# Optimization experiments

Hardware: AMD Instinct MI355X
Metric: run time of the kernel (lower is better)

## Reference

```python
import math
import jax, jax.numpy as jnp
from jax import lax


D_MODEL = 1024
BATCH = 16
SEQ = 2048
DEPTH = 2
DEC_BATCH = 8
DEC_SEQ = 8192

D_PLE = 256
RW_HEADS = 8
RW_HEAD_DIM = 64
RW_WIDTH = RW_HEADS * RW_HEAD_DIM
W_LORA = 64
A_LORA = 64
RW_CONV_COLS = 3 * RW_WIDTH + 2 * W_LORA + A_LORA
DA_HEADS = 4
DA_QK_DIM = 64
DA_V_DIM = 2 * DA_QK_DIM
DA_WIDTH = DA_HEADS * DA_V_DIM
MIX_WIDTH = RW_WIDTH + DA_WIDTH
IN_COLS = RW_CONV_COLS + RW_WIDTH + 4 * DA_WIDTH
CONV_WIDTH = 3
Q_BLOCK = 128
NORM_EPS = 1e-6
LN_X_EPS = 64e-5
KK_EPS = 1e-12
ALIBI_MAX_BIAS = 8.0


def rmsnorm(x, g, eps=NORM_EPS):
    xf = x.astype(jnp.float32)
    y = xf * lax.rsqrt(jnp.mean(xf * xf, axis=-1, keepdims=True) + eps)
    return (y * g.astype(jnp.float32)).astype(x.dtype)


def centred_conv(x, w, b):
    pad = CONV_WIDTH // 2
    S = x.shape[1]
    xp = jnp.pad(x, ((0, 0), (pad, pad), (0, 0)))
    out = b
    for i in range(CONV_WIDTH):
        out = out + xp[:, i:i + S] * w[i]
    return out


def both_dirs(t):
    tm = jnp.moveaxis(t, 1, 0)
    return jnp.stack([tm, tm[::-1]], axis=1)


def rwkv7_mixer(c, w0, w_up, a0, a_up, k_k, k_a, r_k, ln_g, ln_b):
    f32 = jnp.float32
    B, S, _ = c.shape
    H, N = RW_HEADS, RW_HEAD_DIM
    o = 3 * RW_WIDTH
    r = c[..., :RW_WIDTH].astype(f32).reshape(B, S, H, N)
    k = c[..., RW_WIDTH:2 * RW_WIDTH].astype(f32).reshape(B, S, H, N)
    v = c[..., 2 * RW_WIDTH:o].astype(f32).reshape(B, S, H, N)
    zw = c[..., o:o + 2 * W_LORA].astype(f32).reshape(B, S, 2, W_LORA)
    za = c[..., o + 2 * W_LORA:].astype(f32)
    w_logit = w0.astype(f32) + jnp.einsum('bsdr,drc->bsdc', jnp.tanh(zw), w_up.astype(f32))
    decay = jnp.exp(-jnp.exp(-jax.nn.softplus(-w_logit) - 0.5)).reshape(B, S, 2, H, N)
    a = jax.nn.sigmoid(a0.astype(f32) + za @ a_up.astype(f32)).reshape(B, S, H, N)
    kk = k * k_k.astype(f32).reshape(H, N)
    kk = kk * lax.rsqrt(jnp.sum(kk * kk, axis=-1, keepdims=True) + KK_EPS)
    k = k * (1.0 + (a - 1.0) * k_a.astype(f32).reshape(H, N))
    dtm = jnp.moveaxis(decay, 1, 0)
    w_s = jnp.stack([dtm[:, :, 0], dtm[::-1, :, 1]], axis=1)
    xs = (both_dirs(r), w_s, both_dirs(k), both_dirs(v), both_dirs(-kk), both_dirs(kk * a))

    def step(state, inp):
        r_t, w_t, k_t, v_t, a_t, b_t = inp
        sa = jnp.einsum('dbhij,dbhj->dbhi', state, a_t)
        state = (state * w_t[..., None, :] + sa[..., :, None] * b_t[..., None, :]
                 + v_t[..., :, None] * k_t[..., None, :])
        y_t = jnp.einsum('dbhij,dbhj->dbhi', state, r_t)
        return state, y_t

    state0 = jnp.zeros((2, B, H, N, N), f32)
    _, ys = lax.scan(step, state0, xs)
    y = jnp.moveaxis(ys[:, 0] + ys[::-1, 1], 0, 1)
    mu = jnp.mean(y, axis=-1, keepdims=True)
    var = jnp.mean(jnp.square(y - mu), axis=-1, keepdims=True)
    y = ((y - mu) * lax.rsqrt(var + LN_X_EPS) * ln_g.astype(f32).reshape(H, N)
         + ln_b.astype(f32).reshape(H, N))
    bonus = jnp.sum(r * k * r_k.astype(f32), axis=-1, keepdims=True) * v
    return (y + bonus).reshape(B, S, RW_WIDTH)


def diff_attention_mixer(q, k, v, q_norm, k_norm, lam_vec, subln, lam_init):
    f32 = jnp.float32
    B, S, _ = q.shape
    H, d, dv = DA_HEADS, DA_QK_DIM, DA_V_DIM
    q = rmsnorm(q.reshape(B, S, H, 2, d), q_norm) * (d ** -0.5)
    k = rmsnorm(k.reshape(B, S, H, 2, d), k_norm)
    v = v.reshape(B, S, H, dv)
    lv = lam_vec.astype(f32)
    lam = jnp.exp(jnp.sum(lv[0] * lv[1])) - jnp.exp(jnp.sum(lv[2] * lv[3])) + lam_init
    slopes = 2.0 ** (-ALIBI_MAX_BIAS * jnp.arange(1, H + 1, dtype=f32) / H)
    nb = S // Q_BLOCK
    q_blocks = jnp.moveaxis(q.reshape(B, nb, Q_BLOCK, H, 2, d), 1, 0)
    starts = jnp.arange(nb, dtype=jnp.int32) * Q_BLOCK
    kpos = jnp.arange(S, dtype=jnp.int32)

    def attend(args):
        qb, q0 = args
        s = jnp.einsum('bqhmd,bkhmd->bhmqk', qb, k, preferred_element_type=f32)
        qpos = q0 + jnp.arange(Q_BLOCK, dtype=jnp.int32)
        dist = jnp.abs(qpos[:, None] - kpos[None, :]).astype(f32)
        s = s - slopes[None, :, None, None, None] * dist
        pr = jax.nn.softmax(s, axis=-1)
        att = pr[:, :, 0] - lam * pr[:, :, 1]
        return jnp.einsum('bhqk,bkhe->bqhe', att.astype(v.dtype), v)

    o = lax.map(attend, (q_blocks, starts))
    o = jnp.moveaxis(o, 0, 1).reshape(B, S, H, dv)
    o = rmsnorm(o, subln) * (1.0 - lam_init)
    return o.reshape(B, S, DA_WIDTH)


def hybrid_layer(h, p_i, lam_init, prm):
    u = rmsnorm(h, prm['norm_pre'])
    proj = u @ prm['w_in']
    o0 = RW_CONV_COLS
    o1 = o0 + RW_WIDTH
    o2 = o1 + DA_WIDTH
    o3 = o2 + DA_WIDTH
    o4 = o3 + DA_WIDTH
    c = centred_conv(proj[..., :o0], prm['rw_conv_w'], prm['rw_conv_b'])
    y_rw = rwkv7_mixer(c, prm['rw_w0'], prm['rw_w_up'], prm['rw_a0'], prm['rw_a_up'],
                       prm['rw_k_k'], prm['rw_k_a'], prm['rw_r_k'], prm['rw_ln_g'], prm['rw_ln_b'])
    y_rw = y_rw.astype(h.dtype) * jax.nn.silu(proj[..., o0:o1])
    y_da = diff_attention_mixer(proj[..., o1:o2], proj[..., o2:o3], proj[..., o3:o4],
                                prm['da_q_norm'], prm['da_k_norm'], prm['da_lambda'],
                                prm['da_subln'], lam_init)
    y_da = y_da.astype(h.dtype) * jax.nn.silu(proj[..., o4:])
    h = h + jnp.concatenate([y_rw, y_da], axis=-1) @ prm['w_out']
    e = rmsnorm(p_i @ prm['ple_proj'], prm['ple_norm'])
    gate = jax.nn.sigmoid(h @ prm['ple_gate_w'] + prm['ple_gate_b'])
    return h + gate * e


def run_trunk(x, p, params):
    h = x
    for i in range(DEPTH):
        prm = {name: arr[i] for name, arr in params.items()}
        lam_init = 0.8 - 0.6 * math.exp(-0.3 * i)
        h = hybrid_layer(h, p[i], lam_init, prm)
    return h


def setup_inputs(seed: int = 0) -> dict:
    key = jax.random.key(seed)
    ks = jax.random.split(key, 32)
    f32 = jnp.float32

    def nrm(k, shape, s):
        return s * jax.random.normal(k, shape, f32)

    return {
        'x_prompt': nrm(ks[0], (BATCH, SEQ, D_MODEL), 1.0),
        'x_sample': nrm(ks[1], (DEC_BATCH, DEC_SEQ, D_MODEL), 1.0),
        'p_prompt': nrm(ks[2], (DEPTH, BATCH, SEQ, D_PLE), 1.0),
        'p_sample': nrm(ks[3], (DEPTH, DEC_BATCH, DEC_SEQ, D_PLE), 1.0),
        'norm_pre': 1.0 + nrm(ks[4], (DEPTH, D_MODEL), 0.05),
        'w_in': nrm(ks[5], (DEPTH, D_MODEL, IN_COLS), D_MODEL ** -0.5),
        'w_out': nrm(ks[6], (DEPTH, MIX_WIDTH, D_MODEL), MIX_WIDTH ** -0.5),
        'rw_conv_w': jnp.array([0.25, 1.0, 0.25], f32)[None, :, None]
                     + nrm(ks[7], (DEPTH, CONV_WIDTH, RW_CONV_COLS), 0.05),
        'rw_conv_b': nrm(ks[8], (DEPTH, RW_CONV_COLS), 0.01),
        'rw_w0': nrm(ks[9], (DEPTH, 2, RW_WIDTH), 1.0) - 0.5,
        'rw_w_up': nrm(ks[10], (DEPTH, 2, W_LORA, RW_WIDTH), 0.5 * W_LORA ** -0.5),
        'rw_a0': nrm(ks[11], (DEPTH, RW_WIDTH), 0.1),
        'rw_a_up': nrm(ks[12], (DEPTH, A_LORA, RW_WIDTH), 0.5 * A_LORA ** -0.5),
        'rw_k_k': 0.85 + nrm(ks[13], (DEPTH, RW_WIDTH), 0.05),
        'rw_k_a': 1.0 + nrm(ks[14], (DEPTH, RW_WIDTH), 0.05),
        'rw_r_k': nrm(ks[15], (DEPTH, RW_HEADS, RW_HEAD_DIM), 0.1),
        'rw_ln_g': 1.0 + nrm(ks[16], (DEPTH, RW_WIDTH), 0.05),
        'rw_ln_b': nrm(ks[17], (DEPTH, RW_WIDTH), 0.01),
        'da_q_norm': 1.0 + nrm(ks[18], (DEPTH, 2, DA_QK_DIM), 0.05),
        'da_k_norm': 1.0 + nrm(ks[19], (DEPTH, 2, DA_QK_DIM), 0.05),
        'da_lambda': nrm(ks[20], (DEPTH, 4, DA_QK_DIM), 0.1),
        'da_subln': 1.0 + nrm(ks[21], (DEPTH, DA_V_DIM), 0.05),
        'ple_proj': nrm(ks[22], (DEPTH, D_PLE, D_MODEL), D_PLE ** -0.5),
        'ple_norm': 1.0 + nrm(ks[23], (DEPTH, D_MODEL), 0.05),
        'ple_gate_w': nrm(ks[24], (DEPTH, D_MODEL, D_MODEL), D_MODEL ** -0.5),
        'ple_gate_b': nrm(ks[25], (DEPTH, D_MODEL), 0.01),
    }


def reference(x_prompt, x_sample, p_prompt, p_sample, norm_pre, w_in, w_out,
              rw_conv_w, rw_conv_b, rw_w0, rw_w_up, rw_a0, rw_a_up, rw_k_k, rw_k_a, rw_r_k,
              rw_ln_g, rw_ln_b, da_q_norm, da_k_norm, da_lambda, da_subln,
              ple_proj, ple_norm, ple_gate_w, ple_gate_b):
    params = dict(norm_pre=norm_pre, w_in=w_in, w_out=w_out,
                  rw_conv_w=rw_conv_w, rw_conv_b=rw_conv_b, rw_w0=rw_w0, rw_w_up=rw_w_up,
                  rw_a0=rw_a0, rw_a_up=rw_a_up, rw_k_k=rw_k_k, rw_k_a=rw_k_a, rw_r_k=rw_r_k,
                  rw_ln_g=rw_ln_g, rw_ln_b=rw_ln_b, da_q_norm=da_q_norm, da_k_norm=da_k_norm,
                  da_lambda=da_lambda, da_subln=da_subln, ple_proj=ple_proj, ple_norm=ple_norm,
                  ple_gate_w=ple_gate_w, ple_gate_b=ple_gate_b)
    y_prompt = run_trunk(x_prompt, p_prompt, params)
    y_sample = run_trunk(x_sample, p_sample, params)
    return (y_prompt, y_sample)
```

## Files before the change

### kernel.hip

```cpp
#include <hip/hip_runtime.h>
#include <hip/hip_cooperative_groups.h>
#include <cstdio>
namespace cg = cooperative_groups;

#define DI __device__ __forceinline__
typedef __attribute__((ext_vector_type(8))) short bf16x8;
typedef __attribute__((ext_vector_type(16))) float f32x16;
typedef __attribute__((ext_vector_type(4))) float f32x4;
typedef __attribute__((ext_vector_type(2))) float f32x2;
typedef __attribute__((ext_vector_type(4))) unsigned u32x4;
typedef __attribute__((ext_vector_type(2))) unsigned u32x2;
typedef unsigned short bf16_t;
#define MFMA(a, b, c) __builtin_amdgcn_mfma_f32_32x32x16_bf16((a), (b), (c), 0, 0, 0)

constexpr int DM = 1024;
constexpr int NP = 16 * 2048;
constexpr int NS = 8 * 8192;
constexpr int NTOK = NP + NS;
constexpr int DPLE = 256;
constexpr int IN_COLS = 4288;
constexpr int NIN = 4352;
constexpr int CRW = 1792;
constexpr int GS = NS;
constexpr float LOG2E = 1.4426950408889634f;
// ... 22 lines not shown
  f32x2 v = {a, b};
  bf2 r = __builtin_convertvector(v, bf2);
  return __builtin_bit_cast(unsigned, r);
}
DI bf16_t f2bf(float a) { return (bf16_t)(pack2(a, 0.f) & 0xffffu); }
DI float bf2f(unsigned short u) { return __uint_as_float(((unsigned)u) << 16); }
DI float bflo(unsigned u) { return __uint_as_float(u << 16); }
DI float bfhi(unsigned u) { return __uint_as_float(u & 0xffff0000u); }
template <int CTRL> DI float dppf(float x) {
  return __int_as_float(__builtin_amdgcn_update_dpp(0, __float_as_int(x), CTRL, 0xF, 0xF, true));
}
DI float red4(float x) { x += dppf<0xB1>(x); x += dppf<0x4E>(x); return x; }
DI float red8(float x) { x = red4(x); x += dppf<0x141>(x); return x; }
DI float red32(float x) {
  x += __shfl_xor(x, 1); x += __shfl_xor(x, 2); x += __shfl_xor(x, 4); x += __shfl_xor(x, 8); x += __shfl_xor(x, 16);
  return x;
}
DI float sigmoidf_(float x) { return __builtin_amdgcn_rcpf(1.f + __expf(-x)); }
DI float siluf_(float x) { return x * __builtin_amdgcn_rcpf(1.f + __expf(-x)); }
DI float tanhf_(float x) { return 1.f - 2.f * __builtin_amdgcn_rcpf(1.f + __expf(2.f * x)); }
DI int opq(int x) { asm volatile("" : "+v"(x)); return x; }
DI int opqs(int x) { asm volatile("" : "+s"(x)); return x; }
DI int crow(int i, int h) { return (i & 3) + 8 * (i >> 2) + 4 * h; }

DI void transpose_convert(const float* __restrict__ src, int K, int N, bf16_t* __restrict__ dst, int Nd, int mode,
                          const float* __restrict__ rowscale, float* lds) {
  const int tid = opq(threadIdx.x);
  const int tk = K >> 6, tn = Nd >> 6;
  for (int t = blockIdx.x; t < tk * tn; t += gridDim.x) {
    const int k0 = (t % tk) << 6, n0 = (t / tk) << 6;
    int sn0 = n0;
    if (mode == 1) sn0 = (n0 < 1728) ? n0 : (n0 < 1792 ? -1 : n0 - 64);
    __syncthreads();
#pragma unroll
    for (int it = 0; it < 2; ++it) {
      const int kk = (tid >> 4) + 32 * it, n4 = (tid & 15) * 4;
      f32x4 v = {0.f, 0.f, 0.f, 0.f};
      if (sn0 >= 0) v = *(const f32x4*)(src + (size_t)(k0 + kk) * N + sn0 + n4);
      const float sc = rowscale ? rowscale[k0 + kk] : 1.f;
      lds[kk * 65 + n4 + 0] = v[0] * sc; lds[kk * 65 + n4 + 1] = v[1] * sc;
      lds[kk * 65 + n4 + 2] = v[2] * sc; lds[kk * 65 + n4 + 3] = v[3] * sc;
    }
    __syncthreads();
    const int nn = tid >> 3, k8 = (tid & 7) * 8;
    u32x4 o;
    o[0] = pack2(lds[(k8 + 0) * 65 + nn], lds[(k8 + 1) * 65 + nn]);
    o[1] = pack2(lds[(k8 + 2) * 65 + nn], lds[(k8 + 3) * 65 + nn]);
    o[2] = pack2(lds[(k8 + 4) * 65 + nn], lds[(k8 + 5) * 65 + nn]);
    o[3] = pack2(lds[(k8 + 6) * 65 + nn], lds[(k8 + 7) * 65 + nn]);
    *(u32x4*)(dst + (size_t)(n0 + nn) * K + k0 + k8) = o;
  }
}

DI void phase_weights(const Params& P, char* lds) {
  float* l = (float*)lds;
  for (int L = 0; L < 2; ++L) {
    transpose_convert(P.w_in + (size_t)L * DM * IN_COLS, DM, IN_COLS, P.WIN + (size_t)L * NIN * DM, NIN, 1, P.norm_pre + L * DM, l);
    transpose_convert(P.w_out + (size_t)L * DM * DM, DM, DM, P.WOUT + (size_t)L * DM * DM, DM, 0, nullptr, l);
    transpose_convert(P.ple_proj + (size_t)L * DPLE * DM, DPLE, DM, P.WPLE + (size_t)L * DM * DPLE, DM, 0, nullptr, l);
    transpose_convert(P.gate_w + (size_t)L * DM * DM, DM, DM, P.WGATE + (size_t)L * DM * DM, DM, 0, nullptr, l);
    for (int d = 0; d < 2; ++d)
      transpose_convert(P.w_up + (size_t)(L * 2 + d) * 64 * 512, 64, 512, P.WUPT + (size_t)(L * 2 + d) * 512 * 64, 512, 0, nullptr, l);
    transpose_convert(P.a_up + (size_t)L * 64 * 512, 64, 512, P.AUPT + (size_t)L * 512 * 64, 512, 0, nullptr, l);
  }
  if (blockIdx.x == 0 && threadIdx.x < 128) {
    const int L = threadIdx.x >> 6, lane = threadIdx.x & 63;
    const float* lv = P.lam_vec + L * 256;
    float s01 = lv[lane] * lv[64 + lane], s23 = lv[128 + lane] * lv[192 + lane];
    float mq = fmaxf(fabsf(P.q_norm[L * 128 + lane]), fabsf(P.q_norm[L * 128 + 64 + lane]));
    float mk = fmaxf(fabsf(P.k_norm[L * 128 + lane]), fabsf(P.k_norm[L * 128 + 64 + lane]));
    for (int o = 32; o >= 1; o >>= 1) {
      s01 += __shfl_xor(s01, o); s23 += __shfl_xor(s23, o);
      mq = fmaxf(mq, __shfl_xor(mq, o)); mk = fmaxf(mk, __shfl_xor(mk, o));
    }
    if (lane == 0) {
      const float lam_init = 0.8f - 0.6f * expf(-0.3f * (float)L);
      P.consts[L * 4 + 0] = expf(s01) - expf(s23) + lam_init;
      P.consts[L * 4 + 1] = 8.25f * mq * mk * LOG2E;
      P.consts[L * 4 + 2] = lam_init;
    }
  }
}

DI void phase_prep(const Params& P, int L) {
  const float* h0 = L == 0 ? P.x_prompt : P.out;
  const float* h1 = L == 0 ? P.x_sample : P.out + (size_t)NP * DM;
  const float* p0 = P.p_prompt + (size_t)L * NP * DPLE;
  const float* p1 = P.p_sample + (size_t)L * NS * DPLE;
  const int tidp = opq(threadIdx.x);
  const int lane = tidp & 63;
  const int gw = blockIdx.x * (NTHREADS / 64) + (tidp >> 6), nw = gridDim.x * (NTHREADS / 64);
  for (int tok = gw; tok < NTOK; tok += nw) {
    const float* hr = tok < NP ? h0 + (size_t)tok * DM : h1 + (size_t)(tok - NP) * DM;
    float ss = 0.f;
#pragma unroll
    for (int i = 0; i < 4; ++i) {
      f32x4 v = *(const f32x4*)(hr + i * 256 + lane * 4);
      ss += v[0] * v[0] + v[1] * v[1] + v[2] * v[2] + v[3] * v[3];
      u32x2 o = {pack2(v[0], v[1]), pack2(v[2], v[3])};
      *(u32x2*)(P.X + (size_t)tok * DM + i * 256 + lane * 4) = o;
    }
    for (int o = 32; o >= 1; o >>= 1) ss += __shfl_xor(ss, o);
    if (lane == 0) P.RS[tok] = rsqrtf(ss * (1.f / DM) + 1e-6f);
    const float* pr = tok < NP ? p0 + (size_t)tok * DPLE : p1 + (size_t)(tok - NP) * DPLE;
    f32x4 v = *(const f32x4*)(pr + lane * 4);
    u32x2 o = {pack2(v[0], v[1]), pack2(v[2], v[3])};
    *(u32x2*)(P.PB + (size_t)tok * DPLE + lane * 4) = o;
  }
}

constexpr int GSTR = 144;
constexpr int GA_BYTES = 256 * GSTR;
constexpr int GSTAGE = 2 * GA_BYTES;

DI void gemm_mainloop(const bf16_t* __restrict__ A, int lda, const bf16_t* __restrict__ Bw, int ldb, int K,
                      int m0, int n0, char* lds, f32x16 (&acc)[2][4]) {
  const int tid = opq(threadIdx.x), lane = tid & 63, w = tid >> 6, hh = lane >> 5, r = lane & 31;
  const int wm = w >> 1, wn = w & 1;
#pragma unroll
  for (int mi = 0; mi < 2; ++mi)
#pragma unroll
    for (int ni = 0; ni < 4; ++ni)
#pragma unroll
      for (int i = 0; i < 16; ++i) acc[mi][ni][i] = 0.f;
  const int lrow = tid >> 3, lkc = tid & 7;
  const bf16_t* ap = A + (size_t)(m0 + lrow) * lda + lkc * 8;
  const bf16_t* bp = Bw + (size_t)(n0 + lrow) * ldb + lkc * 8;
  const int nk = K >> 6;
  u32x4 ra[4], rb[4];
#pragma unroll
  for (int i = 0; i < 4; ++i) {
    ra[i] = *(const u32x4*)(ap + (size_t)(64 * i) * lda);
    rb[i] = *(const u32x4*)(bp + (size_t)(64 * i) * ldb);
  }
  __syncthreads();
#pragma unroll
  for (int i = 0; i < 4; ++i) {
    *(u32x4*)(lds + (lrow + 64 * i) * GSTR + lkc * 16) = ra[i];
    *(u32x4*)(lds + GA_BYTES + (lrow + 64 * i) * GSTR + lkc * 16) = rb[i];
  }
  __syncthreads();
  for (int kt = 0; kt < nk; ++kt) {
    const bool more = kt + 1 < nk;
    if (more) {
#pragma unroll
      for (int i = 0; i < 4; ++i) {
        ra[i] = *(const u32x4*)(ap + (size_t)(64 * i) * lda + (kt + 1) * 64);
        rb[i] = *(const u32x4*)(bp + (size_t)(64 * i) * ldb + (kt + 1) * 64);
      }
    }
    __builtin_amdgcn_sched_barrier(0);
    const char* sa = lds + (kt & 1) * GSTAGE + (wm * 64 + r) * GSTR + hh * 16;
    const char* sb = lds + (kt & 1) * GSTAGE + GA_BYTES + (wn * 128 + r) * GSTR + hh * 16;
#pragma unroll
    for (int ks = 0; ks < 4; ++ks) {
      bf16x8 fa[2], fb[4];
#pragma unroll
      for (int mi = 0; mi < 2; ++mi) fa[mi] = *(const bf16x8*)(sa + mi * 32 * GSTR + ks * 32);
#pragma unroll
      for (int ni = 0; ni < 4; ++ni) fb[ni] = *(const bf16x8*)(sb + ni * 32 * GSTR + ks * 32);
#pragma unroll
      for (int mi = 0; mi < 2; ++mi)
#pragma unroll
        for (int ni = 0; ni < 4; ++ni) acc[mi][ni] = MFMA(fb[ni], fa[mi], acc[mi][ni]);
    }
    if (more) {
      char* d = lds + ((kt + 1) & 1) * GSTAGE;
#pragma unroll
      for (int i = 0; i < 4; ++i) {
        *(u32x4*)(d + (lrow + 64 * i) * GSTR + lkc * 16) = ra[i];
        *(u32x4*)(d + GA_BYTES + (lrow + 64 * i) * GSTR + lkc * 16) = rb[i];
      }
    }
    __syncthreads();
  }
}

DI bool xcd_tile(int rd, int nM, int nN, int& mt, int& nt) {
  const int xcd = blockIdx.x & 7, j = blockIdx.x >> 3;
  const int u = (rd * 8 + xcd) * 32 + j;
  if (u >= nM * nN) return false;
  const int band = u / (8 * nN), rem = u % (8 * nN);
  nt = rem >> 3; mt = band * 8 + (rem & 7);
  return true;
}

DI void phase_inproj(const Params& P, int L, const Group& G, char* lds) {
  const int tid = opq(threadIdx.x), lane = tid & 63, w = tid >> 6, hh = lane >> 5, r = lane & 31;
  const int wm = w >> 1, wn = w & 1;
  const int nmt = G.ntok >> 8, ntile = nmt * 17;
  const bf16_t* A = P.X + (size_t)G.tok0 * DM;
  const bf16_t* Bw = P.WIN + (size_t)L * NIN * DM;
  for (int rd = 0; rd * 256 < ntile; ++rd) {
    int mt, nt;
    if (!xcd_tile(rd, nmt, 17, mt, nt)) continue;
    const int m0 = mt << 8, n0 = nt << 8;
    f32x16 acc[2][4];
    gemm_mainloop(A, DM, Bw, DM, DM, m0, n0, lds, acc);
    const int colw = n0 + wn * 128 + 4 * hh;
    if (nt < 7) {
#pragma unroll
      for (int mi = 0; mi < 2; ++mi) {
        const int row = m0 + wm * 64 + mi * 32 + r;
        const float rsv = P.RS[G.tok0 + row];
        bf16_t* dst = P.CR + (size_t)row * CRW + colw;
#pragma unroll
        for (int ni = 0; ni < 4; ++ni)
#pragma unroll
          for (int q4 = 0; q4 < 4; ++q4) {
            u32x2 o = {pack2(acc[mi][ni][4 * q4] * rsv, acc[mi][ni][4 * q4 + 1] * rsv),
                       pack2(acc[mi][ni][4 * q4 + 2] * rsv, acc[mi][ni][4 * q4 + 3] * rsv)};
            *(u32x2*)(dst + ni * 32 + q4 * 8) = o;
          }
      }
    } else if (nt < 9 || nt >= 15) {
      bf16_t* dbase = nt < 9 ? P.GRW : P.GDA;
      const int c0 = colw - (nt < 9 ? 1792 : 3840);
#pragma unroll
      for (int mi = 0; mi < 2; ++mi) {
        const int row = m0 + wm * 64 + mi * 32 + r;
        const float rsv = P.RS[G.tok0 + row];
        bf16_t* dst = dbase + (size_t)row * 512 + c0;
#pragma unroll
        for (int ni = 0; ni < 4; ++ni)
#pragma unroll
          for (int q4 = 0; q4 < 4; ++q4) {
            u32x2 o = {pack2(siluf_(acc[mi][ni][4 * q4] * rsv), siluf_(acc[mi][ni][4 * q4 + 1] * rsv)),
                       pack2(siluf_(acc[mi][ni][4 * q4 + 2] * rsv), siluf_(acc[mi][ni][4 * q4 + 3] * rsv))};
            *(u32x2*)(dst + ni * 32 + q4 * 8) = o;
          }
      }
    } else if (nt < 13) {
      const bool isq = nt < 11;
      bf16_t* dbase = isq ? P.Q : P.KB;
      const int c0 = colw - (isq ? 2304 : 2816);
      const float* g = (isq ? P.q_norm : P.k_norm) + L * 128 + 4 * hh;
      const float osc = isq ? 0.125f * LOG2E : 1.f;
#pragma unroll
      for (int mi = 0; mi < 2; ++mi) {
        const int row = m0 + wm * 64 + mi * 32 + r;
        const float rsv = P.RS[G.tok0 + row];
        bf16_t* dst = dbase + (size_t)row * 512 + c0;
#pragma unroll
        for (int gi = 0; gi < 2; ++gi) {
          float ss = 0.f;
#pragma unroll
          for (int t2 = 0; t2 < 2; ++t2)
#pragma unroll
            for (int i = 0; i < 16; ++i) { const float v = acc[mi][2 * gi + t2][i] * rsv; ss += v * v; }
          ss += __shfl_xor(ss, 32);
          const float sc = rsqrtf(ss * (1.f / 64.f) + 1e-6f) * rsv * osc;
#pragma unroll
          for (int t2 = 0; t2 < 2; ++t2)
#pragma unroll
            for (int q4 = 0; q4 < 4; ++q4) {
              const f32x4 gv = *(const f32x4*)(g + gi * 64 + t2 * 32 + q4 * 8);
              u32x2 o = {pack2(acc[mi][2 * gi + t2][4 * q4] * sc * gv[0], acc[mi][2 * gi + t2][4 * q4 + 1] * sc * gv[1]),
                         pack2(acc[mi][2 * gi + t2][4 * q4 + 2] * sc * gv[2], acc[mi][2 * gi + t2][4 * q4 + 3] * sc * gv[3])};
              *(u32x2*)(dst + (2 * gi + t2) * 32 + q4 * 8) = o;
            }
        }
      }
    } else {
      const int hd = (n0 + wn * 128 - 3328) >> 7;
      const int row0 = m0 + wm * 64;
      const int b = row0 / G.S, s0 = row0 % G.S;
#pragma unroll
      for (int mi = 0; mi < 2; ++mi) {
        const int s = s0 + mi * 32 + r;
        const float rsv = P.RS[G.tok0 + b * G.S + s];
        bf16_t* dst = P.VT + ((size_t)((b * 4 + hd) * 128 + 4 * hh)) * G.S + s;
        const size_t Sz = (size_t)G.S;
#pragma unroll
        for (int ni = 0; ni < 4; ++ni)
#pragma unroll
          for (int q4 = 0; q4 < 4; ++q4) {
            bf16_t* pq = dst + (size_t)(ni * 32 + 8 * q4) * Sz;
            pq[0] = f2bf(acc[mi][ni][4 * q4] * rsv);
            pq[Sz] = f2bf(acc[mi][ni][4 * q4 + 1] * rsv);
            pq[2 * Sz] = f2bf(acc[mi][ni][4 * q4 + 2] * rsv);
            pq[3 * Sz] = f2bf(acc[mi][ni][4 * q4 + 3] * rsv);
            __builtin_amdgcn_sched_barrier(0);
          }
      }
    }
  }
}

DI void phase_outproj(const Params& P, int L, char* lds) {
  const int tid = opq(threadIdx.x), lane = tid & 63, w = tid >> 6, hh = lane >> 5, r = lane & 31;
  const int wm = w >> 1, wn = w & 1;
  const float* h0 = L == 0 ? P.x_prompt : P.out;
  const float* h1 = L == 0 ? P.x_sample : P.out + (size_t)NP * DM;
  const int nmt = NTOK >> 8, ntile = nmt * 4;
  for (int rd2 = 0; rd2 * 256 < 2 * ntile; ++rd2) {
    const bool isE = rd2 * 256 >= ntile;
    int mt, nt;
    if (!xcd_tile(isE ? rd2 - ntile / 256 : rd2, nmt, 4, mt, nt)) continue;
    const int m0 = mt << 8, n0 = nt << 8;
    const int colw = n0 + wn * 128 + 4 * hh;
    f32x16 acc[2][4];
    if (!isE) {
      gemm_mainloop(P.X, DM, P.WOUT + (size_t)L * DM * DM, DM, DM, m0, n0, lds, acc);
#pragma unroll
      for (int mi = 0; mi < 2; ++mi) {
        const int row = m0 + wm * 64 + mi * 32 + r;
        const float* hr = (row < NP ? h0 + (size_t)row * DM : h1 + (size_t)(row - NP) * DM) + colw;
        float* op = P.out + (size_t)row * DM + colw;
        bf16_t* rp = P.R1 + (size_t)row * DM + colw;
#pragma unroll
        for (int ni = 0; ni < 4; ++ni)
#pragma unroll
          for (int q4 = 0; q4 < 4; ++q4) {
            f32x4 hv = *(const f32x4*)(hr + ni * 32 + q4 * 8);
            hv[0] += acc[mi][ni][4 * q4]; hv[1] += acc[mi][ni][4 * q4 + 1];
            hv[2] += acc[mi][ni][4 * q4 + 2]; hv[3] += acc[mi][ni][4 * q4 + 3];
            *(f32x4*)(op + ni * 32 + q4 * 8) = hv;
// ... 247 lines not shown
        for (int i = 0; i < 4; ++i) {
          const int s = 8 * pw + 4 * hh + i;
          oW[s * 64 + nb * 32 + r] = __expf(-0.6065306597126334f * sigmoidf_(w0v + accw[i]));
          oA[s * 64 + nb * 32 + r] = sigmoidf_(a0v + acca[i]);
        }
      }
    }
    asm volatile("" ::: "memory");
    {
      float ag[8], kk[8], ss[8], km[8], bn[8];
#pragma unroll
      for (int i = 0; i < 8; ++i) {
        const int s = 8 * pw + i;
        ag[i] = oA[s * 64 + ln];
        kk[i] = kreg[i] * c_kk;
        ss[i] = kk[i] * kk[i];
        km[i] = kreg[i] * (1.f + (ag[i] - 1.f) * c_ka);
        bn[i] = oR[s * 64 + ln] * km[i] * c_rk;
      }
      red64v<8>(ss);
      red64v<8>(bn);
#pragma unroll
      for (int i = 0; i < 8; ++i) {
        const int s = 8 * pw + i;
        const float kn = kk[i] * rsqrtf(ss[i] + 1e-12f);
        oK[s * 64 + ln] = km[i];
        oA[s * 64 + ln] = -kn;
        oB[s * 64 + ln] = kn * ag[i];
        if (ln == 0) oBon[s] = bn[i];
      }
    }
  };

  __syncthreads();
  if (w >= 4) prepare(0, lds);
  __syncthreads();

  for (int c = 0; c < nc; ++c) {
    char* cbuf = lds + (c & 1) * CB_BYTES;
    if (w < 4) {
      const float* sb = (const float*)cbuf;
      const float* oBon = (const float*)(cbuf + 6 * CB_OP);
      ScanOps cur = scan_load(sb, 0, scs * 8, srow0);
#pragma unroll 1
      for (int s8 = 0; s8 < TC; s8 += 8) {
        f32x2 ykeep = {0.f, 0.f};
#pragma unroll
        for (int u = 0; u < 8; ++u) {
          const int s = s8 + u;
          const ScanOps nxt = scan_load(sb, s + 1 < TC ? s + 1 : s, scs * 8, srow0);
          const f32x2 y = scan_step(st, cur);
          if (u == scs) ykeep = y;
          cur = nxt;
        }
        const int s = s8 + scs;
        const int ts = dir ? S - 1 - (c * TC + s) : c * TC + s;
        const size_t lt = (size_t)b * S + ts;
        const unsigned yv = pack2(ykeep[0], ykeep[1]);
        if (dir == 0) {
          *(unsigned*)(P.X + ((size_t)G.tok0 + lt) * DM + hd * 64 + srow0) = yv;
          const float bon = oBon[s];
          const f32x2 vv = *(const f32x2*)(sb + 5 * TC * 64 + s * 64 + srow0);
          *(unsigned*)(P.BV + lt * 512 + hd * 64 + srow0) = pack2(bon * vv[0], bon * vv[1]);
        } else {
          *(unsigned*)(P.YB + lt * 512 + hd * 64 + srow0) = yv;
        }
      }
    } else if (c + 1 < nc) {
      prepare(c + 1, lds + ((c + 1) & 1) * CB_BYTES);
    }
    __syncthreads();
  }
}

DI void phase_rwkv_final(const Params& P, int L, const Group& G) {
  const int tidp = opq(threadIdx.x);
  const int lane = tidp & 63;
  const int gw = blockIdx.x * (NTHREADS / 64) + (tidp >> 6), nw = gridDim.x * (NTHREADS / 64);
  const f32x4 g0 = *(const f32x4*)(P.ln_g + L * 512 + lane * 8), g1 = *(const f32x4*)(P.ln_g + L * 512 + lane * 8 + 4);
  const f32x4 b0 = *(const f32x4*)(P.ln_b + L * 512 + lane * 8), b1 = *(const f32x4*)(P.ln_b + L * 512 + lane * 8 + 4);
  const float lg[8] = {g0[0], g0[1], g0[2], g0[3], g1[0], g1[1], g1[2], g1[3]};
  const float lb[8] = {b0[0], b0[1], b0[2], b0[3], b1[0], b1[1], b1[2], b1[3]};
  for (int lt = gw; lt < G.ntok; lt += nw) {
    bf16_t* xp = P.X + ((size_t)G.tok0 + lt) * DM + lane * 8;
    const u32x4 yf = *(const u32x4*)xp;
    const u32x4 yb = *(const u32x4*)(P.YB + (size_t)lt * 512 + lane * 8);
    const u32x4 bv = *(const u32x4*)(P.BV + (size_t)lt * 512 + lane * 8);
    const u32x4 gt = *(const u32x4*)(P.GRW + (size_t)lt * 512 + lane * 8);
    float y[8];
    float sum = 0.f;
#pragma unroll
    for (int j = 0; j < 4; ++j) {
      y[2 * j] = bflo(yf[j]) + bflo(yb[j]); y[2 * j + 1] = bfhi(yf[j]) + bfhi(yb[j]);
      sum += y[2 * j] + y[2 * j + 1];
    }
    const float mu = red8(sum) * (1.f / 64.f);
    float vs = 0.f;
#pragma unroll
    for (int j = 0; j < 8; ++j) { y[j] -= mu; vs += y[j] * y[j]; }
    const float rstd = rsqrtf(red8(vs) * (1.f / 64.f) + 64e-5f);
    u32x4 o;
#pragma unroll
    for (int j = 0; j < 4; ++j) {
      const float o0 = (y[2 * j] * rstd * lg[2 * j] + lb[2 * j] + bflo(bv[j])) * bflo(gt[j]);
      const float o1 = (y[2 * j + 1] * rstd * lg[2 * j + 1] + lb[2 * j + 1] + bfhi(bv[j])) * bfhi(gt[j]);
      o[j] = pack2(o0, o1);
    }
    *(u32x4*)xp = o;
  }
}

constexpr int AT_K = 64 * GSTR;
constexpr int AT_STAGE = 2 * AT_K + 128 * GSTR;

DI void attn_item(const Params& P, int L_, const Group& G, int item, char* lds) {
  const int L = opqs(__builtin_amdgcn_readfirstlane(L_));
  const int tid = opq(threadIdx.x), lane = tid & 63, w = tid >> 6, hh = lane >> 5, r = lane & 31;
  const int S = G.S, nqb = S >> 7;
  const int qblk = item % nqb, bh = item / nqb, hd = bh & 3, b = bh >> 2;
  const int map = w & 1, qb = w >> 1;
  const int q0 = qblk * 128 + qb * 32;
  const size_t ltq = (size_t)b * S + q0 + r;
  bf16x8 qf[4];
  {
    const bf16_t* qp = P.Q + ltq * 512 + hd * 128 + map * 64 + hh * 8;
#pragma unroll
    for (int ks = 0; ks < 4; ++ks) qf[ks] = *(const bf16x8*)(qp + ks * 16);
  }
  f32x16 o[4];
#pragma unroll
  for (int d = 0; d < 4; ++d)
#pragma unroll
    for (int i = 0; i < 16; ++i) o[d][i] = 0.f;
  f32x16 accl;
#pragma unroll
  for (int i = 0; i < 16; ++i) accl[i] = 0.f;
  const float slope2 = exp2f(-2.f * (float)(hd + 1)) * LOG2E;
  float so[16];
#pragma unroll
  for (int i = 0; i < 16; ++i) so[i] = slope2 * (float)(16 * (i >> 3) + (i & 7));
  bf16x8 ones;
#pragma unroll
  for (int j = 0; j < 8; ++j) ones[j] = (short)0x3F80;
  const float lam = P.consts[L * 4 + 0], C2 = P.consts[L * 4 + 1], lam_init = P.consts[L * 4 + 2];
  const float qposf = (float)(q0 + r);
  const int Dz = (int)ceilf(150.f / slope2);
  const int Q0 = qblk * 128;
  const int tlo = (Q0 - 63 - Dz) < 0 ? 0 : (Q0 - 63 - Dz) / 64 + 1;
  const int thx = min(S >> 6, (Q0 + 127 + Dz + 63) / 64);
  const int nt = thx - tlo;
  const int lrow = tid >> 3, lck = tid & 7;
  const bf16_t* k0p = P.KB + ((size_t)b * S + tlo * 64 + lrow) * 512 + hd * 128 + lck * 8;
  const bf16_t* v0p = P.VT + ((size_t)((b * 4 + hd) * 128 + lrow)) * S + tlo * 64 + lck * 8;
  u32x4 rk0, rk1, rv0, rv1;
  rk0 = *(const u32x4*)(k0p); rk1 = *(const u32x4*)(k0p + 64);
  rv0 = *(const u32x4*)(v0p); rv1 = *(const u32x4*)(v0p + (size_t)64 * S);
  __syncthreads();
  *(u32x4*)(lds + lrow * GSTR + lck * 16) = rk0;
  *(u32x4*)(lds + AT_K + lrow * GSTR + lck * 16) = rk1;
  *(u32x4*)(lds + 2 * AT_K + lrow * GSTR + lck * 16) = rv0;
  *(u32x4*)(lds + 2 * AT_K + (lrow + 64) * GSTR + lck * 16) = rv1;
  __syncthreads();
  const int krow = (r & ~12) | ((r & 4) << 1) | ((r & 8) >> 1);
  for (int t = 0; t < nt; ++t) {
    const bool more = t + 1 < nt;
    if (more) {
      rk0 = *(const u32x4*)(k0p + (size_t)(t + 1) * 64 * 512); rk1 = *(const u32x4*)(k0p + (size_t)(t + 1) * 64 * 512 + 64);
      rv0 = *(const u32x4*)(v0p + (t + 1) * 64); rv1 = *(const u32x4*)(v0p + (size_t)64 * S + (t + 1) * 64);
    }
    __builtin_amdgcn_sched_barrier(0);
    const char* kbuf = lds + (t & 1) * AT_STAGE + map * AT_K;
    const char* vbuf = lds + (t & 1) * AT_STAGE + 2 * AT_K;
    f32x16 s0, s1;
    const int kt0 = (tlo + t) * 64;
    const float base = (float)(kt0 + 8 * hh) - qposf;
    if (kt0 + 63 < q0) {
      const float bl = fmaf(slope2, base, -C2), bl2 = bl + 32.f * slope2;
#pragma unroll
      for (int i = 0; i < 16; ++i) { s0[i] = bl + so[i]; s1[i] = bl2 + so[i]; }
    } else if (kt0 > q0 + 31) {
      const float br = fmaf(-slope2, base, -C2), br2 = br - 32.f * slope2;
#pragma unroll
      for (int i = 0; i < 16; ++i) { s0[i] = br - so[i]; s1[i] = br2 - so[i]; }
    } else {
#pragma unroll
      for (int i = 0; i < 16; ++i) {
        const float d0 = base + (float)(16 * (i >> 3) + (i & 7));
        s0[i] = fmaf(fabsf(d0), -slope2, -C2);
        s1[i] = fmaf(fabsf(d0 + 32.f), -slope2, -C2);
      }
    }
#pragma unroll
    for (int ks = 0; ks < 4; ++ks) {
      const bf16x8 a0 = *(const bf16x8*)(kbuf + krow * GSTR + ks * 32 + hh * 16);
      const bf16x8 a1 = *(const bf16x8*)(kbuf + (32 + krow) * GSTR + ks * 32 + hh * 16);
      s0 = MFMA(a0, qf[ks], s0);
      s1 = MFMA(a1, qf[ks], s1);
    }
    bf16x8 pf[4];
    {
      u32x4 pk[4];
#pragma unroll
      for (int i = 0; i < 16; i += 2) {
        const float e0 = __builtin_amdgcn_exp2f(s0[i]), e1 = __builtin_amdgcn_exp2f(s0[i + 1]);
        const float e2 = __builtin_amdgcn_exp2f(s1[i]), e3 = __builtin_amdgcn_exp2f(s1[i + 1]);
        pk[i >> 3][(i & 7) >> 1] = pack2(e0, e1);
        pk[2 + (i >> 3)][(i & 7) >> 1] = pack2(e2, e3);
      }
#pragma unroll
      for (int j = 0; j < 4; ++j) pf[j] = __builtin_bit_cast(bf16x8, pk[j]);
    }
#pragma unroll
    for (int j = 0; j < 4; ++j) accl = MFMA(ones, pf[j], accl);
#pragma unroll
    for (int dvb = 0; dvb < 4; ++dvb)
#pragma unroll
      for (int j = 0; j < 4; ++j) {
        const bf16x8 va = *(const bf16x8*)(vbuf + (dvb * 32 + r) * GSTR + (16 * j + 8 * hh) * 2);
        o[dvb] = MFMA(va, pf[j], o[dvb]);
      }
    if (more) {
      char* d = lds + ((t + 1) & 1) * AT_STAGE;
      *(u32x4*)(d + lrow * GSTR + lck * 16) = rk0;
      *(u32x4*)(d + AT_K + lrow * GSTR + lck * 16) = rk1;
      *(u32x4*)(d + 2 * AT_K + lrow * GSTR + lck * 16) = rv0;
      *(u32x4*)(d + 2 * AT_K + (lrow + 64) * GSTR + lck * 16) = rv1;
    }
    __syncthreads();
  }
  const float linv = 1.f / accl[0];
  float* comb = (float*)lds;
  if (map == 1) {
#pragma unroll
    for (int dvb = 0; dvb < 4; ++dvb)
#pragma unroll
      for (int i = 0; i < 16; ++i) comb[(qb * 64 + dvb * 16 + i) * 64 + lane] = o[dvb][i] * linv;
  }
  __syncthreads();
  if (map == 0) {
    float ss = 0.f;
#pragma unroll
    for (int dvb = 0; dvb < 4; ++dvb)
#pragma unroll
      for (int i = 0; i < 16; ++i) {
        const float v = o[dvb][i] * linv - lam * comb[(qb * 64 + dvb * 16 + i) * 64 + lane];
        o[dvb][i] = v; ss += v * v;
      }
    ss += __shfl_xor(ss, 32);
    const float sc = rsqrtf(ss * (1.f / 128.f) + 1e-6f) * (1.f - lam_init);
    const bf16_t* gp = P.GDA + ltq * 512 + hd * 128;
    bf16_t* yp = P.X + ((size_t)G.tok0 + ltq) * DM + 512 + hd * 128;
    const float* sl = P.subln + L * 128;
#pragma unroll
    for (int dvb = 0; dvb < 4; ++dvb)
#pragma unroll
      for (int q4 = 0; q4 < 4; ++q4) {
        const int dv = dvb * 32 + 8 * q4 + 4 * hh;
        const u32x2 g = *(const u32x2*)(gp + dv);
        const f32x4 s4 = *(const f32x4*)(sl + dv);
        u32x2 ov = {pack2(o[dvb][4 * q4] * sc * s4[0] * bflo(g[0]), o[dvb][4 * q4 + 1] * sc * s4[1] * bfhi(g[0])),
                    pack2(o[dvb][4 * q4 + 2] * sc * s4[2] * bflo(g[1]), o[dvb][4 * q4 + 3] * sc * s4[3] * bfhi(g[1]))};
        *(u32x2*)(yp + dv) = ov;
      }
  }
}

DI void phase_mixers(const Params& P, int L, const Group& G, int* ctr, char* lds, int* s_item, int mode = 0) {
  const int nscan = mode == 2 ? 0 : G.B * 16;
  const int nattn = mode == 1 ? 0 : G.B * 4 * (G.S >> 7);
  const int total = nscan + nattn;
  for (;;) {
    __syncthreads();
    if (threadIdx.x == 0) *s_item = atomicAdd(ctr, 1);
    __syncthreads();
    const int it = *s_item;
    if (it >= total) break;
    if (it < nscan) scan_task(P, L, G, it, lds);
    else attn_item(P, L, G, it - nscan, lds);
  }
}

__global__ void __launch_bounds__(NTHREADS) fwd_megakernel(Params P) {
  __shared__ __attribute__((aligned(16))) char lds[LDS_BYTES];
  __shared__ int s_item;
  cg::grid_group grid = cg::this_grid();
  phase_weights(P, lds);
  for (int ph = 0; ph < 18; ++ph) {
    const int L = ph / 9, k = ph % 9;
    const int g = (k >= 4 && k <= 6) ? 1 : 0;
    Group G;
    G.tok0 = g ? NP : 0; G.B = g ? 8 : 16; G.S = g ? 8192 : 2048; G.ntok = g ? NS : NP;
#ifdef PROBE_SCAN
    if (k == 2 || k == 5) { phase_mixers(P, L, G, P.ctr + 64 + (L * 2 + g) * 16, lds, &s_item, 1); grid.sync(); }
#endif
#ifdef PROBE_ATTN
    if (k == 2 || k == 5) { phase_mixers(P, L, G, P.ctr + 128 + (L * 2 + g) * 16, lds, &s_item, 2); grid.sync(); }
#endif
#ifdef PROBE_INPROJ
    if (k == 1 || k == 4) { phase_inproj(P, L, G, lds); grid.sync(); }
#endif
    if (k == 0) phase_prep(P, L);
    else if (k == 1 || k == 4) phase_inproj(P, L, G, lds);
    else if (k == 2 || k == 5) phase_mixers(P, L, G, P.ctr + (L * 2 + g) * 16, lds, &s_item);
    else if (k == 3 || k == 6) phase_rwkv_final(P, L, G);
    else if (k == 7) phase_outproj(P, L, lds);
    else phase_gate(P, L, lds);
    grid.sync();
  }
}

extern "C" void kernel_launch(void* const* d_in, const int* in_sizes, int n_in, void* d_out, int out_size, void* d_ws,
                              size_t ws_size, hipStream_t stream) {
  Params P{};
  const float* const* in = (const float* const*)d_in;
  P.x_prompt = in[0]; P.x_sample = in[1]; P.p_prompt = in[2]; P.p_sample = in[3];
  P.norm_pre = in[4]; P.w_in = in[5]; P.w_out = in[6]; P.conv_w = in[7]; P.conv_b = in[8];
  P.w0 = in[9]; P.w_up = in[10]; P.a0 = in[11]; P.a_up = in[12]; P.k_k = in[13]; P.k_a = in[14];
  P.r_k = in[15]; P.ln_g = in[16]; P.ln_b = in[17]; P.q_norm = in[18]; P.k_norm = in[19];
  P.lam_vec = in[20]; P.subln = in[21]; P.ple_proj = in[22]; P.ple_norm = in[23];
  P.gate_w = in[24]; P.gate_b = in[25];
  P.out = (float*)d_out;
  char* ws = (char*)d_ws;
  size_t off = 0;
  auto take = [&](size_t bytes) { char* p = ws + off; off += (bytes + 255) & ~(size_t)255; return p; };
  P.ctr = (int*)take(1024);
  P.consts = (float*)take(1024);
  P.X = (bf16_t*)take((size_t)NTOK * DM * 2);
  P.PB = (bf16_t*)take((size_t)NTOK * DPLE * 2);
  P.RS = (float*)take((size_t)NTOK * 4);
  P.WIN = (bf16_t*)take((size_t)2 * NIN * DM * 2);
  P.WOUT = (bf16_t*)take((size_t)2 * DM * DM * 2);
  P.WPLE = (bf16_t*)take((size_t)2 * DM * DPLE * 2);
  P.WGATE = (bf16_t*)take((size_t)2 * DM * DM * 2);
  P.WUPT = (bf16_t*)take((size_t)4 * 512 * 64 * 2);
  P.AUPT = (bf16_t*)take((size_t)2 * 512 * 64 * 2);
  P.CR = (bf16_t*)take((size_t)GS * CRW * 2);
  P.GRW = (bf16_t*)take((size_t)GS * 512 * 2);
  P.Q = (bf16_t*)take((size_t)GS * 512 * 2);
  P.KB = (bf16_t*)take((size_t)GS * 512 * 2);
  P.VT = (bf16_t*)take((size_t)GS * 512 * 2);
  P.GDA = (bf16_t*)take((size_t)GS * 512 * 2);
  P.YB = (bf16_t*)take((size_t)GS * 512 * 2);
  P.BV = (bf16_t*)take((size_t)GS * 512 * 2);
  P.R1 = P.CR;
  P.R2 = P.GRW;
  P.EPART = (float*)P.VT;
  if (off > ws_size) { fprintf(stderr, "workspace too small: need %zu have %zu\n", off, ws_size); return; }
  hipMemsetAsync(P.ctr, 0, 1024, stream);
  static int grid_blocks = 0;
  if (!grid_blocks) {
    int dev = 0, cus = 0, per_cu = 0;
    hipGetDevice(&dev);
    hipDeviceGetAttribute(&cus, hipDeviceAttributeMultiprocessorCount, dev);
    hipOccupancyMaxActiveBlocksPerMultiprocessor(&per_cu, fwd_megakernel, NTHREADS, 0);
    if (per_cu < 1) { fprintf(stderr, "occupancy query returned %d\n", per_cu); per_cu = 1; }
    grid_blocks = 256;
    if (cus < 256) fprintf(stderr, "unexpected CU count %d\n", cus);
  }
  void* args[] = {&P};
  hipError_t e = hipLaunchCooperativeKernel((void*)fwd_megakernel, dim3(grid_blocks), dim3(NTHREADS), args, 0, stream);
  if (e != hipSuccess) fprintf(stderr, "cooperative launch failed: %s (grid %d)\n", hipGetErrorString(e), grid_blocks);
}
```

Before: 12.33 ms.

## Double-buffer GEMM LDS fragments and deepen attention K/V prefetch to two tiles

In the GEMM inner loop, LDS fragments for the next k-substep are loaded while MFMAs for the current substep run, with sched barriers to keep the order. In the attention kernel, global K/V loads are now issued two tiles ahead using two register sets and an unrolled-by-two loop, so global memory latency has more compute to hide behind. This raises register pressure, which may reduce occupancy. Out-of-range prefetches are clamped to the last tile, adding redundant loads.

```diff
diff --git a/kernel.hip b/kernel.hip
--- a/kernel.hip
+++ b/kernel.hip
@@ -198,17 +198,25 @@
     __builtin_amdgcn_sched_barrier(0);
     const char* sa = lds + (kt & 1) * GSTAGE + (wm * 64 + r) * GSTR + hh * 16;
     const char* sb = lds + (kt & 1) * GSTAGE + GA_BYTES + (wn * 128 + r) * GSTR + hh * 16;
+    bf16x8 fa[2][2], fb[2][4];
+#pragma unroll
+    for (int mi = 0; mi < 2; ++mi) fa[0][mi] = *(const bf16x8*)(sa + mi * 32 * GSTR);
+#pragma unroll
+    for (int ni = 0; ni < 4; ++ni) fb[0][ni] = *(const bf16x8*)(sb + ni * 32 * GSTR);
 #pragma unroll
     for (int ks = 0; ks < 4; ++ks) {
-      bf16x8 fa[2], fb[4];
-#pragma unroll
-      for (int mi = 0; mi < 2; ++mi) fa[mi] = *(const bf16x8*)(sa + mi * 32 * GSTR + ks * 32);
-#pragma unroll
-      for (int ni = 0; ni < 4; ++ni) fb[ni] = *(const bf16x8*)(sb + ni * 32 * GSTR + ks * 32);
+      if (ks < 3) {
+#pragma unroll
+        for (int mi = 0; mi < 2; ++mi) fa[(ks + 1) & 1][mi] = *(const bf16x8*)(sa + mi * 32 * GSTR + (ks + 1) * 32);
+#pragma unroll
+        for (int ni = 0; ni < 4; ++ni) fb[(ks + 1) & 1][ni] = *(const bf16x8*)(sb + ni * 32 * GSTR + (ks + 1) * 32);
+      }
+      __builtin_amdgcn_sched_barrier(0);
 #pragma unroll
       for (int mi = 0; mi < 2; ++mi)
 #pragma unroll
-        for (int ni = 0; ni < 4; ++ni) acc[mi][ni] = MFMA(fb[ni], fa[mi], acc[mi][ni]);
+        for (int ni = 0; ni < 4; ++ni) acc[mi][ni] = MFMA(fb[ks & 1][ni], fa[ks & 1][mi], acc[mi][ni]);
+      __builtin_amdgcn_sched_barrier(0);
     }
     if (more) {
       char* d = lds + ((kt + 1) & 1) * GSTAGE;
@@ -762,23 +770,27 @@
   const int lrow = tid >> 3, lck = tid & 7;
   const bf16_t* k0p = P.KB + ((size_t)b * S + tlo * 64 + lrow) * 512 + hd * 128 + lck * 8;
   const bf16_t* v0p = P.VT + ((size_t)((b * 4 + hd) * 128 + lrow)) * S + tlo * 64 + lck * 8;
-  u32x4 rk0, rk1, rv0, rv1;
-  rk0 = *(const u32x4*)(k0p); rk1 = *(const u32x4*)(k0p + 64);
-  rv0 = *(const u32x4*)(v0p); rv1 = *(const u32x4*)(v0p + (size_t)64 * S);
+  u32x4 ra0, ra1, ra2, ra3, rb0, rb1, rb2, rb3;
+  auto ldtile = [&](int tt, u32x4& x0, u32x4& x1, u32x4& x2, u32x4& x3) {
+    const int tc = tt < nt ? tt : nt - 1;
+    x0 = *(const u32x4*)(k0p + (size_t)tc * 64 * 512); x1 = *(const u32x4*)(k0p + (size_t)tc * 64 * 512 + 64);
+    x2 = *(const u32x4*)(v0p + tc * 64); x3 = *(const u32x4*)(v0p + (size_t)64 * S + tc * 64);
+  };
+  auto sttile = [&](int slot, const u32x4& x0, const u32x4& x1, const u32x4& x2, const u32x4& x3) {
+    char* d = lds + slot * AT_STAGE;
+    *(u32x4*)(d + lrow * GSTR + lck * 16) = x0;
+    *(u32x4*)(d + AT_K + lrow * GSTR + lck * 16) = x1;
+    *(u32x4*)(d + 2 * AT_K + lrow * GSTR + lck * 16) = x2;
+    *(u32x4*)(d + 2 * AT_K + (lrow + 64) * GSTR + lck * 16) = x3;
+  };
+  ldtile(0, ra0, ra1, ra2, ra3);
+  ldtile(1, rb0, rb1, rb2, rb3);
   __syncthreads();
-  *(u32x4*)(lds + lrow * GSTR + lck * 16) = rk0;
-  *(u32x4*)(lds + AT_K + lrow * GSTR + lck * 16) = rk1;
-  *(u32x4*)(lds + 2 * AT_K + lrow * GSTR + lck * 16) = rv0;
-  *(u32x4*)(lds + 2 * AT_K + (lrow + 64) * GSTR + lck * 16) = rv1;
+  sttile(0, ra0, ra1, ra2, ra3);
+  ldtile(2, ra0, ra1, ra2, ra3);
   __syncthreads();
   const int krow = (r & ~12) | ((r & 4) << 1) | ((r & 8) >> 1);
-  for (int t = 0; t < nt; ++t) {
-    const bool more = t + 1 < nt;
-    if (more) {
-      rk0 = *(const u32x4*)(k0p + (size_t)(t + 1) * 64 * 512); rk1 = *(const u32x4*)(k0p + (size_t)(t + 1) * 64 * 512 + 64);
-      rv0 = *(const u32x4*)(v0p + (t + 1) * 64); rv1 = *(const u32x4*)(v0p + (size_t)64 * S + (t + 1) * 64);
-    }
-    __builtin_amdgcn_sched_barrier(0);
+  auto compute = [&](int t) {
     const char* kbuf = lds + (t & 1) * AT_STAGE + map * AT_K;
     const char* vbuf = lds + (t & 1) * AT_STAGE + 2 * AT_K;
     f32x16 s0, s1;
@@ -829,13 +841,20 @@
         const bf16x8 va = *(const bf16x8*)(vbuf + (dvb * 32 + r) * GSTR + (16 * j + 8 * hh) * 2);
         o[dvb] = MFMA(va, pf[j], o[dvb]);
       }
-    if (more) {
-      char* d = lds + ((t + 1) & 1) * AT_STAGE;
-      *(u32x4*)(d + lrow * GSTR + lck * 16) = rk0;
-      *(u32x4*)(d + AT_K + lrow * GSTR + lck * 16) = rk1;
-      *(u32x4*)(d + 2 * AT_K + lrow * GSTR + lck * 16) = rv0;
-      *(u32x4*)(d + 2 * AT_K + (lrow + 64) * GSTR + lck * 16) = rv1;
-    }
+  };
+  for (int t = 0; t < nt; t += 2) {
+    compute(t);
+    sttile(1, rb0, rb1, rb2, rb3);
+    __builtin_amdgcn_sched_barrier(0);
+    ldtile(t + 3, rb0, rb1, rb2, rb3);
+    __builtin_amdgcn_sched_barrier(0);
+    __syncthreads();
+    if (t + 1 >= nt) break;
+    compute(t + 1);
+    sttile(0, ra0, ra1, ra2, ra3);
+    __builtin_amdgcn_sched_barrier(0);
+    ldtile(t + 4, ra0, ra1, ra2, ra3);
+    __builtin_amdgcn_sched_barrier(0);
     __syncthreads();
   }
   const float linv = 1.f / accl[0];
```

Result: no change. 12.27 ms (-0.5%).
